# Kernel optimization log

Measured on AMD Instinct MI355X. Metric: run time of the kernel, lower is better.

The kernel has to match this reference:

```python
"""Hybrid decoder block: parallel gated merge (Griffin-style) of a causal multi-scale pooling mixer (PoolFormer-style) and an HGRN2 gated linear recurrence with state expansion, followed by a dense SwiGLU FFN.

Inputs:  x (BATCH, SEQ, D_MODEL) float32 plus per-layer parameters (leading DEPTH axis).
Output:  (BATCH, SEQ, D_MODEL), final RMSNorm applied.
"""
import jax, jax.numpy as jnp
from jax import lax

D_MODEL = 4096
BATCH = 1
SEQ = 8192
DEPTH = 1

EPS = 1e-6
POOL_WIDTH = D_MODEL // 2
POOL_WINDOWS = (2, 4, 8, 16)
N_POOL_GROUPS = len(POOL_WINDOWS)
POOL_GROUP = POOL_WIDTH // N_POOL_GROUPS
HGRN_WIDTH = D_MODEL // 2
HGRN_HEAD_DIM = 128
HGRN_HEADS = HGRN_WIDTH // HGRN_HEAD_DIM
CHUNK = 64
D_FF = -(-8 * D_MODEL // (3 * 256)) * 256
N_IN = POOL_WIDTH + 4 * HGRN_WIDTH + 2 * D_MODEL
SPLITS = (POOL_WIDTH,
          POOL_WIDTH + HGRN_WIDTH,
          POOL_WIDTH + 2 * HGRN_WIDTH,
          POOL_WIDTH + 3 * HGRN_WIDTH,
          POOL_WIDTH + 4 * HGRN_WIDTH,
          POOL_WIDTH + 4 * HGRN_WIDTH + D_MODEL)


def rms_norm(x, w):
    xf = x.astype(jnp.float32)
    y = xf * lax.rsqrt(jnp.mean(xf * xf, axis=-1, keepdims=True) + EPS)
    return (y * w.astype(jnp.float32)).astype(x.dtype)


def causal_multiscale_pool(z):
    """z: (B,T,POOL_WIDTH) -> (B,T,N_POOL_GROUPS,POOL_GROUP) float32.
    Group g: mean over trailing window POOL_WINDOWS[g] (positions max(0,t-w+1)..t, pad excluded) minus z_t."""
    B, T, _ = z.shape
    zf = z.astype(jnp.float32).reshape(B, T, N_POOL_GROUPS, POOL_GROUP)
    cs = jnp.concatenate([jnp.zeros((B, 1, N_POOL_GROUPS, POOL_GROUP), jnp.float32),
                          jnp.cumsum(zf, axis=1)], axis=1)
    t = jnp.arange(T)
    outs = []
    for gi, w in enumerate(POOL_WINDOWS):
        start = jnp.maximum(t + 1 - w, 0)
        window_sum = cs[:, 1:, gi] - cs[:, start, gi]
        count = (t + 1 - start).astype(jnp.float32)[None, :, None]
        outs.append(window_sum / count)
    pooled = jnp.stack(outs, axis=2)
    return pooled - zf


def hgrn2_chunkwise(q, k, v, log_f):
    """q,k,log_f: (B,T,H,DK); v: (B,T,H,DV), float32.
    S_t = diag(f_t) S_{t-1} + k_t v_t^T,  o_t = S_t^T q_t, with k_t = 1 - f_t. Returns (B,T,H,DV)."""
    B, T, H, DK = q.shape
    DV = v.shape[-1]
    n = T // CHUNK

    def to_chunks(a):
        return a.reshape(B, n, CHUNK, H, a.shape[-1]).transpose(1, 0, 3, 2, 4)

    qc, kc, vc, gc = to_chunks(q), to_chunks(k), to_chunks(v), to_chunks(log_f)
    causal = jnp.tril(jnp.ones((CHUNK, CHUNK), dtype=bool))[:, :, None]

    def step(S, inp):
        qb, kb, vb, gb = inp
        b = jnp.cumsum(gb, axis=2)
        diff = b[:, :, :, None, :] - b[:, :, None, :, :]
        decay = jnp.exp(jnp.where(causal, diff, -jnp.inf))
        scores = jnp.einsum('bhtk,bhtsk,bhsk->bhts', qb, decay, kb)
        o_intra = jnp.einsum('bhts,bhsv->bhtv', scores, vb)
        o_inter = jnp.einsum('bhtk,bhkv->bhtv', qb * jnp.exp(b), S)
        b_end = b[:, :, -1:, :]
        k_dec = kb * jnp.exp(b_end - b)
        S_new = jnp.exp(b_end[:, :, 0, :])[..., None] * S + jnp.einsum('bhsk,bhsv->bhkv', k_dec, vb)
        return S_new, o_intra + o_inter

    S0 = jnp.zeros((B, H, DK, DV), jnp.float32)
    _, ys = lax.scan(step, S0, (qc, kc, vc, gc))
    return ys.transpose(1, 0, 3, 2, 4).reshape(B, T, H, DV)


def setup_inputs(seed: int = 0) -> dict:
    key = jax.random.key(seed)
    ks = jax.random.split(key, 16)
    f32 = jnp.float32

    def dense(k, shape, fan_in):
        return jax.random.normal(k, shape, f32) * (fan_in ** -0.5)

    def gain(k, shape):
        return 1.0 + 0.02 * jax.random.normal(k, shape, f32)

    L = DEPTH
    return {
        "x": jax.random.normal(ks[0], (BATCH, SEQ, D_MODEL), f32),
        "g_mix": gain(ks[1], (L, D_MODEL)),
        "w_in": dense(ks[2], (L, D_MODEL, N_IN), D_MODEL),
        "w_pool_group": dense(ks[3], (L, N_POOL_GROUPS, POOL_GROUP, POOL_GROUP), POOL_GROUP),
        "pool_scale": gain(ks[4], (L, POOL_WIDTH)),
        "lb_param": 0.5 * jax.random.normal(ks[5], (L + 1, HGRN_WIDTH), f32),
        "hgrn_norm": gain(ks[6], (L, HGRN_WIDTH)),
        "w_up_pool": dense(ks[7], (L, POOL_WIDTH, D_MODEL), POOL_WIDTH),
        "w_up_hgrn": dense(ks[8], (L, HGRN_WIDTH, D_MODEL), HGRN_WIDTH),
        "w_out": dense(ks[9], (L, D_MODEL, D_MODEL), D_MODEL),
        "g_ffn": gain(ks[10], (L, D_MODEL)),
        "w_ffn_gate": dense(ks[11], (L, D_MODEL, D_FF), D_MODEL),
        "w_ffn_up": dense(ks[12], (L, D_MODEL, D_FF), D_MODEL),
        "w_ffn_down": dense(ks[13], (L, D_FF, D_MODEL), D_FF),
        "g_final": gain(ks[14], (D_MODEL,)),
    }


def reference(x, g_mix, w_in, w_pool_group, pool_scale, lb_param, hgrn_norm,
              w_up_pool, w_up_hgrn, w_out, g_ffn, w_ffn_gate, w_ffn_up, w_ffn_down, g_final):
    B, T, _ = x.shape
    f32 = jnp.float32
    lower_bounds = jnp.cumsum(jax.nn.softmax(lb_param.astype(f32), axis=0), axis=0)

    def heads(a):
        return a.reshape(B, T, HGRN_HEADS, HGRN_HEAD_DIM)

    h = x
    for l in range(DEPTH):
        u = rms_norm(h, g_mix[l])
        proj = u @ w_in[l]
        z_pool, q, f_logit, i_in, o_gate, gate_a, gate_b = jnp.split(proj, SPLITS, axis=-1)

        pooled = causal_multiscale_pool(z_pool).astype(x.dtype)
        y_pool = jnp.einsum('btng,nge->btne', pooled, w_pool_group[l])
        y_pool = (y_pool * pool_scale[l].reshape(N_POOL_GROUPS, POOL_GROUP)).reshape(B, T, POOL_WIDTH)

        lb = lower_bounds[l]
        f = lb + (1.0 - lb) * jax.nn.sigmoid(f_logit.astype(f32))
        k = 1.0 - f
        log_f = jnp.log(f)
        qh = jax.nn.silu(q.astype(f32))
        o = hgrn2_chunkwise(heads(qh), heads(k), heads(i_in.astype(f32)), heads(log_f))
        o = rms_norm(o, hgrn_norm[l].reshape(HGRN_HEADS, HGRN_HEAD_DIM))
        y_hgrn = (o.reshape(B, T, HGRN_WIDTH) * jax.nn.silu(o_gate.astype(f32))).astype(x.dtype)

        merged = (jax.nn.sigmoid(gate_a) * (y_pool @ w_up_pool[l])
                  + jax.nn.sigmoid(gate_b) * (y_hgrn @ w_up_hgrn[l]))
        h = h + merged @ w_out[l]

        v = rms_norm(h, g_ffn[l])
        h = h + (jax.nn.silu(v @ w_ffn_gate[l]) * (v @ w_ffn_up[l])) @ w_ffn_down[l]

    return rms_norm(h, g_final)
```

## Files before the change

kernel.hip:

```cpp
#include <hip/hip_runtime.h>
#include <cstdio>
#include <cstdint>

#ifndef PROBE_DUP
#define PROBE_DUP -1
#endif
#ifndef PROBE_REPS
#define PROBE_REPS 1
#endif
#ifndef MK_N_LAUNCHES
#define MK_N_LAUNCHES 1
#endif

namespace pg8 {
#define PG8_LAS __attribute__((address_space(3)))
typedef unsigned short bf16_t;
typedef short bf16x8 __attribute__((ext_vector_type(8)));
typedef float f32x4 __attribute__((ext_vector_type(4)));
typedef unsigned u32x4 __attribute__((ext_vector_type(4)));
typedef unsigned u32x2 __attribute__((ext_vector_type(2)));
constexpr int BM = 256, BK = 64, HALF = 128, HTB = HALF * BK * 2  , STAGE_BYTES = 8 * HTB, NXCD = 8, WGM = 8;

__host__ __device__ __forceinline__ int lds_byte(int r, int c) { const int st = (r >> 4) * 2 + (c >> 5), rr = r & 15, cc = c & 31, ob = rr * 64 + cc * 2; return st * 1024 + (ob ^ (((ob >> 9) & 1) << 5)); }
__host__ __device__ __forceinline__ void stage_rc(int b, int& R, int& C) { const int st = b / 1024, sb = b % 1024, swz = sb ^ (((sb >> 9) & 1) << 5); R = (st >> 1) * 16 + swz / 64; C = (st & 1) * 32 + (swz % 64) / 2; }
// ... 330 lines not shown
    static constexpr bool PERM = true;
    float* X; const bf16* GT;
    __device__ __forceinline__ void operator()(const f32x4 (&acc)[2][2][4][2], const Unit& u, int wr, int wc, int fr, int fq) const {
        const int row0 = u.pm * BM + wr * 64 + fr, col0 = u.pn * BM + wc * 32 + 8 * fq;
#pragma unroll
        for (int ai = 0; ai < 2; ++ai)
#pragma unroll
            for (int m = 0; m < 4; ++m) { const size_t ro = (size_t)(row0 + ai * HALF + m * 16) * D + col0;
#pragma unroll
                for (int bj = 0; bj < 2; ++bj) { const pg8::u32x4 gw = *(const pg8::u32x4*)(GT + ro + bj * HALF);
                    f32x4 v0 = acc[ai][bj][m][0], v1 = acc[ai][bj][m][1];
                    v0[0] *= bf_lo(gw.x); v0[1] *= bf_hi(gw.x); v0[2] *= bf_lo(gw.y); v0[3] *= bf_hi(gw.y);
                    v1[0] *= bf_lo(gw.z); v1[1] *= bf_hi(gw.z); v1[2] *= bf_lo(gw.w); v1[3] *= bf_hi(gw.w);
                    *(f32x4*)(X + ro + bj * HALF) = v0; *(f32x4*)(X + ro + bj * HALF + 4) = v1; } }
    }
};
struct EpiGateAddBf16 {
    static constexpr bool PERM = true;
    const float* X; const bf16* GT; bf16* O;
    __device__ __forceinline__ void operator()(const f32x4 (&acc)[2][2][4][2], const Unit& u, int wr, int wc, int fr, int fq) const {
        const int row0 = u.pm * BM + wr * 64 + fr, col0 = u.pn * BM + wc * 32 + 8 * fq;
#pragma unroll
        for (int ai = 0; ai < 2; ++ai)
#pragma unroll
            for (int m = 0; m < 4; ++m) { const size_t ro = (size_t)(row0 + ai * HALF + m * 16) * D + col0;
#pragma unroll
                for (int bj = 0; bj < 2; ++bj) { const pg8::u32x4 gw = *(const pg8::u32x4*)(GT + ro + bj * HALF);
                    const f32x4 x0 = *(const f32x4*)(X + ro + bj * HALF), x1 = *(const f32x4*)(X + ro + bj * HALF + 4);
                    f32x4 v0 = acc[ai][bj][m][0], v1 = acc[ai][bj][m][1];
                    v0[0] = x0[0] + v0[0] * bf_lo(gw.x); v0[1] = x0[1] + v0[1] * bf_hi(gw.x); v0[2] = x0[2] + v0[2] * bf_lo(gw.y); v0[3] = x0[3] + v0[3] * bf_hi(gw.y);
                    v1[0] = x1[0] + v1[0] * bf_lo(gw.z); v1[1] = x1[1] + v1[1] * bf_hi(gw.z); v1[2] = x1[2] + v1[2] * bf_lo(gw.w); v1[3] = x1[3] + v1[3] * bf_hi(gw.w);
                    pg8::u32x4 w; w.x = cvt_pk_bf16(v0[0], v0[1]); w.y = cvt_pk_bf16(v0[2], v0[3]); w.z = cvt_pk_bf16(v1[0], v1[1]); w.w = cvt_pk_bf16(v1[2], v1[3]);
                    *(pg8::u32x4*)(O + ro + bj * HALF) = w; } }
    }
};
template <bool WITH_HB> struct EpiResid {
    static constexpr bool PERM = true;
    const float* R; float* H; bf16* HB; const float* gain; float* SSQ;
    __device__ __forceinline__ void operator()(const f32x4 (&acc)[2][2][4][2], const Unit& u, int wr, int wc, int fr, int fq) const {
        const int row0 = u.pm * BM + wr * 64 + fr, col0 = u.pn * BM + wc * 32 + 8 * fq;
        f32x4 gv[2][2];
        if (WITH_HB) {
#pragma unroll
            for (int bj = 0; bj < 2; ++bj)
#pragma unroll
                for (int n = 0; n < 2; ++n) gv[bj][n] = *(const f32x4*)(gain + col0 + bj * HALF + 4 * n);
        }
#pragma unroll
        for (int ai = 0; ai < 2; ++ai)
#pragma unroll
            for (int m = 0; m < 4; ++m) { const int row = row0 + ai * HALF + m * 16; const size_t ro = (size_t)row * D + col0; float ss = 0.f;
#pragma unroll
                for (int bj = 0; bj < 2; ++bj) {
                    const f32x4 h0 = *(const f32x4*)(R + ro + bj * HALF) + acc[ai][bj][m][0], h1 = *(const f32x4*)(R + ro + bj * HALF + 4) + acc[ai][bj][m][1];
                    ss += (h0[0] * h0[0] + h0[1] * h0[1]) + (h0[2] * h0[2] + h0[3] * h0[3]) + (h1[0] * h1[0] + h1[1] * h1[1]) + (h1[2] * h1[2] + h1[3] * h1[3]);
                    *(f32x4*)(H + ro + bj * HALF) = h0; *(f32x4*)(H + ro + bj * HALF + 4) = h1;
                    if (WITH_HB) { const f32x4 a0 = h0 * gv[bj][0], a1 = h1 * gv[bj][1];
                        pg8::u32x4 w; w.x = cvt_pk_bf16(a0[0], a0[1]); w.y = cvt_pk_bf16(a0[2], a0[3]); w.z = cvt_pk_bf16(a1[0], a1[1]); w.w = cvt_pk_bf16(a1[2], a1[3]);
                        *(pg8::u32x4*)(HB + ro + bj * HALF) = w; }
                }
                ss += __shfl_xor(ss, 16); ss += __shfl_xor(ss, 32);
                if (fq == 0) SSQ[(size_t)(u.pn * 4 + wc) * T + row] = ss;
            }
    }
};
struct EpiNull {
    static constexpr bool PERM = true;
    __device__ __forceinline__ void operator()(const f32x4 (&acc)[2][2][4][2], const Unit&, int, int, int, int) const {
#pragma unroll
        for (int ai = 0; ai < 2; ++ai)
#pragma unroll
            for (int bj = 0; bj < 2; ++bj)
#pragma unroll
                for (int m = 0; m < 4; ++m)
#pragma unroll
                    for (int n = 0; n < 2; ++n) asm volatile("" :: "v"(acc[ai][bj][m][n]));
    }
};
struct EpiSwiGLU {
    static constexpr bool PERM = true;
    bf16* O; const LAS float* RS; int pm_lo;
    __device__ __forceinline__ void operator()(const f32x4 (&acc)[2][2][4][2], const Unit& u, int wr, int wc, int fr, int fq) const {
        const int row0 = u.pm * BM + wr * 64 + fr, col0 = u.pn * HALF + wc * 32 + 8 * fq;
#pragma unroll
        for (int ai = 0; ai < 2; ++ai)
#pragma unroll
            for (int m = 0; m < 4; ++m) { const int row = row0 + ai * HALF + m * 16; const float r = RS[row - pm_lo * BM];
                float o[8];
#pragma unroll
                for (int n = 0; n < 2; ++n)
#pragma unroll
                    for (int j = 0; j < 4; ++j) { const float gt = acc[ai][0][m][n][j] * r, up = acc[ai][1][m][n][j] * r; o[4 * n + j] = fsilu(gt) * up; }
                pg8::u32x4 w; w.x = cvt_pk_bf16(o[0], o[1]); w.y = cvt_pk_bf16(o[2], o[3]); w.z = cvt_pk_bf16(o[4], o[5]); w.w = cvt_pk_bf16(o[6], o[7]);
                *(pg8::u32x4*)(O + (size_t)row * DFF + col0) = w; }
    }
};

struct Frame {
    LAS unsigned char* lds;
    volatile LAS unsigned* MISC;
    gu32* ctl;
    int tid, lane, wave;
    int vcu, G;
};
__device__ __forceinline__ float wave_sum(float v) {
#pragma unroll
    for (int o = 1; o < 64; o <<= 1) v += __shfl_xor(v, o);
    return v;
}
__device__ __forceinline__ void p0_transpose_item(const float* W, int N, bf16* WT, int ldt, int rowmode, LAS float* scr, int kb, int nb, int lane) {
    const int k0 = 64 * kb, n0 = 32 * nb;
    const int lk = lane >> 3, ln = (lane & 7) * 4;
#pragma unroll
    for (int i = 0; i < 8; ++i) { const int kk = 8 * i + lk; const f32x4 v = *(const GAS f32x4*)(W + (size_t)(k0 + kk) * N + n0 + ln);
        scr[kk * 33 + ln] = v[0]; scr[kk * 33 + ln + 1] = v[1]; scr[kk * 33 + ln + 2] = v[2]; scr[kk * 33 + ln + 3] = v[3]; }
    LDS_WAIT(); asm volatile("" ::: "memory");
    const int c = lane & 7;
#pragma unroll
    for (int j = 0; j < 4; ++j) { const int n = (lane >> 3) + 8 * j; const LAS float* s = scr + (8 * c) * 33 + n;
        v4u o; o.x = pk2(s[0 * 33], s[1 * 33]); o.y = pk2(s[2 * 33], s[3 * 33]); o.z = pk2(s[4 * 33], s[5 * 33]); o.w = pk2(s[6 * 33], s[7 * 33]);
        const int ng = n0 + n; const int row = rowmode == 0 ? ng : ((ng >> 7) * 256 + (rowmode == 2 ? 128 : 0) + (ng & 127));
        *(GAS v4u*)(WT + (size_t)row * ldt + k0 + 8 * c) = o; }
    LDS_WAIT(); asm volatile("" ::: "memory");
}
__device__ __forceinline__ void p0_transpose_matrix(const float* W, int K, int N, bf16* WT, int ldt, int rowmode, LAS float* scr, int gw, int NGW, int lane) {
    const int nblk = N / 32, nitems = (K / 64) * nblk;
    for (int it = gw; it < nitems; it += NGW) p0_transpose_item(W, N, WT, ldt, rowmode, scr, it / nblk, it % nblk, lane);
}

template <int W>
__device__ __forceinline__ void pool_item(const bf16* Z, bf16* P, int t4, int c8) {
    v4u rows[W + 3];
#pragma unroll
    for (int i = 0; i < W + 3; ++i) { const int t = t4 - (W - 1) + i; rows[i] = (t >= 0) ? *(const GAS v4u*)(Z + (size_t)t * PW + c8) : (v4u){0u, 0u, 0u, 0u}; }
    float s[8];
#pragma unroll
    for (int j = 0; j < 8; ++j) s[j] = 0.f;
#pragma unroll
    for (int i = 0; i < W - 1; ++i) { const v4u q = rows[i];
        s[0] += pg8::bf_lo(q.x); s[1] += pg8::bf_hi(q.x); s[2] += pg8::bf_lo(q.y); s[3] += pg8::bf_hi(q.y); s[4] += pg8::bf_lo(q.z); s[5] += pg8::bf_hi(q.z); s[6] += pg8::bf_lo(q.w); s[7] += pg8::bf_hi(q.w); }
#pragma unroll
    for (int r = 0; r < 4; ++r) {
        const v4u q = rows[W - 1 + r]; const float z[8] = {pg8::bf_lo(q.x), pg8::bf_hi(q.x), pg8::bf_lo(q.y), pg8::bf_hi(q.y), pg8::bf_lo(q.z), pg8::bf_hi(q.z), pg8::bf_lo(q.w), pg8::bf_hi(q.w)};
#pragma unroll
        for (int j = 0; j < 8; ++j) s[j] += z[j];
        const int t = t4 + r; const float inv = 1.0f / (float)(t + 1 < W ? t + 1 : W);
        v4u o; o.x = pk2(s[0] * inv - z[0], s[1] * inv - z[1]); o.y = pk2(s[2] * inv - z[2], s[3] * inv - z[3]); o.z = pk2(s[4] * inv - z[4], s[5] * inv - z[5]); o.w = pk2(s[6] * inv - z[6], s[7] * inv - z[7]);
        *(GAS v4u*)(P + (size_t)t * PW + c8) = o;
        const v4u d = rows[r];
        s[0] -= pg8::bf_lo(d.x); s[1] -= pg8::bf_hi(d.x); s[2] -= pg8::bf_lo(d.y); s[3] -= pg8::bf_hi(d.y); s[4] -= pg8::bf_lo(d.z); s[5] -= pg8::bf_hi(d.z); s[6] -= pg8::bf_lo(d.w); s[7] -= pg8::bf_hi(d.w);
    }
}

constexpr int HG_QA = 0, HG_KA = HG_QA + 8704, HG_KDT = HG_KA + 8704, HG_VT = HG_KDT + 10240, HG_ST = HG_VT + 10240, HG_P = HG_ST + 34816, HG_OCT = HG_P + 2560, HG_DEC = HG_OCT + 2048, HG_SSQ = HG_DEC + 512, HG_END = HG_SSQ + 1024;
static_assert(HG_END <= RING_BYTES, "HGRN LDS map");
typedef short bf16x8_t __attribute__((ext_vector_type(8)));
template <bool FULL>
__device__ __forceinline__ void hgrn_pass(LAS unsigned char* lds, int h, int sc, const bf16* QS, const bf16* Gl, const bf16* KK, const bf16* Vv, const bf16* OG, const float* hnorm,
                                          float* Ubuf, float* Dtot, const float* Sin, bf16* YH, int tid, int lane, int w) {
    const int k = tid & 127, ro = tid >> 7, fr = lane & 15, q = lane >> 4;
    LAS bf16* QA = (LAS bf16*)(lds + HG_QA); LAS bf16* KA = (LAS bf16*)(lds + HG_KA); LAS bf16* KDT = (LAS bf16*)(lds + HG_KDT); LAS bf16* VT = (LAS bf16*)(lds + HG_VT);
    LAS bf16* ST = (LAS bf16*)(lds + HG_ST); LAS bf16* Pm = (LAS bf16*)(lds + HG_P); LAS float* OCT = (LAS float*)(lds + HG_OCT); LAS float* DEC = (LAS float*)(lds + HG_DEC); LAS float* SSQ = (LAS float*)(lds + HG_SSQ);
    const size_t item = (size_t)(h * 16 + sc);
    f32x4 S[8];
#pragma unroll
    for (int kb = 0; kb < 8; ++kb) {
        if (FULL) {
#pragma unroll
            for (int r = 0; r < 4; ++r) S[kb][r] = Sin[(item << 14) + (size_t)(16 * kb + 4 * q + r) * 128 + 16 * w + fr];
        } else S[kb] = (f32x4){0.f, 0.f, 0.f, 0.f};
    }
    if (FULL) { for (int i = tid; i < 32 * 40; i += 512) Pm[i] = 0; }
    const size_t cb = (size_t)h * HD;
    const int t00 = sc * 512;
    const float hn = FULL ? hnorm[h * HD + 16 * w + fr] : 0.f;
    float btot = 0.f;
    unsigned short cg[8], ck[8], cv[8], cq[8], ng[8], nk[8], nv[8], nq[8], og[8];
#pragma unroll
    for (int j = 0; j < 8; ++j) { const size_t ro_ = (size_t)(t00 + 8 * ro + j) * HW + cb + k; cg[j] = Gl[ro_]; ck[j] = KK[ro_]; cv[j] = Vv[ro_]; cq[j] = FULL ? QS[ro_] : (unsigned short)0; }
#pragma unroll
    for (int j = 0; j < 8; ++j) { const size_t ro_ = (size_t)(t00 + 32 + 8 * ro + j) * HW + cb + k; ng[j] = Gl[ro_]; nk[j] = KK[ro_]; nv[j] = Vv[ro_]; nq[j] = FULL ? QS[ro_] : (unsigned short)0; }
    if (FULL) {
#pragma unroll
        for (int tb = 0; tb < 2; ++tb)
#pragma unroll
            for (int r = 0; r < 4; ++r) og[tb * 4 + r] = OG[(size_t)(t00 + 16 * tb + 4 * q + r) * HW + cb + 16 * w + fr];
    }
#pragma unroll 1
    for (int blk = 0; blk < 16; ++blk) {
        const int t0 = t00 + 32 * blk;
        unsigned short mg[8], mk[8], mv[8], mq[8], nog[8];
        { const int tp = (blk < 14 ? t0 + 64 : t0);
#pragma unroll
          for (int j = 0; j < 8; ++j) { const size_t ro_ = (size_t)(tp + 8 * ro + j) * HW + cb + k; mg[j] = Gl[ro_]; mk[j] = KK[ro_]; mv[j] = Vv[ro_]; mq[j] = FULL ? QS[ro_] : (unsigned short)0; } }
        if (FULL) { const int tp = (blk < 15 ? t0 + 32 : t0);
#pragma unroll
            for (int tb = 0; tb < 2; ++tb)
#pragma unroll
                for (int r = 0; r < 4; ++r) nog[tb * 4 + r] = OG[(size_t)(tp + 16 * tb + 4 * q + r) * HW + cb + 16 * w + fr];
        }
        float c[8]; c[0] = bf2f(cg[0]);
#pragma unroll
        for (int j = 1; j < 8; ++j) c[j] = c[j - 1] + bf2f(cg[j]);
        OCT[ro * 128 + k] = c[7];
        __syncthreads();
        const float o0 = OCT[k], o1 = OCT[128 + k], o2 = OCT[256 + k], o3 = OCT[384 + k];
        const float off = (ro > 0 ? o0 : 0.f) + (ro > 1 ? o1 : 0.f) + (ro > 2 ? o2 : 0.f); const float b32 = (o0 + o1) + (o2 + o3);
        btot += b32;
        { unsigned kdw[4], vw[4];
#pragma unroll
          for (int j = 0; j < 8; j += 2) {
              const float b0 = off + c[j], b1 = off + c[j + 1]; const float k0 = bf2f(ck[j]), k1 = bf2f(ck[j + 1]);
              kdw[j >> 1] = pk2(k0 * __expf(b32 - b0), k1 * __expf(b32 - b1)); vw[j >> 1] = (unsigned)cv[j] | ((unsigned)cv[j + 1] << 16);
              if (FULL) { const float e0 = __expf(b0), e1 = __expf(b1); const float i0 = __expf(fminf(-b0, 80.f)), i1 = __expf(fminf(-b1, 80.f));
                  QA[(8 * ro + j) * 136 + k] = (bf16)f2bf(bf2f(cq[j]) * e0); QA[(8 * ro + j + 1) * 136 + k] = (bf16)f2bf(bf2f(cq[j + 1]) * e1);
                  KA[(8 * ro + j) * 136 + k] = (bf16)f2bf(k0 * i0); KA[(8 * ro + j + 1) * 136 + k] = (bf16)f2bf(k1 * i1); }
          }
          *(LAS v4u*)(KDT + k * 40 + 8 * ro) = (v4u){kdw[0], kdw[1], kdw[2], kdw[3]};
          *(LAS v4u*)(VT + k * 40 + 8 * ro) = (v4u){vw[0], vw[1], vw[2], vw[3]}; }
        if (ro == 0) DEC[k] = __expf(b32);
        if (FULL) {
#pragma unroll
            for (int kb = 0; kb < 8; ++kb) { v2u wv; wv.x = pk2(S[kb][0], S[kb][1]); wv.y = pk2(S[kb][2], S[kb][3]); *(LAS v2u*)(ST + (16 * w + fr) * 136 + 16 * kb + 4 * q) = wv; }
        }
        __syncthreads();
        f32x4 oacc[2] = {(f32x4){0.f, 0.f, 0.f, 0.f}, (f32x4){0.f, 0.f, 0.f, 0.f}};
        const bf16x8_t bV = *(const LAS bf16x8_t*)(VT + (16 * w + fr) * 40 + 8 * q);
        if (FULL) {
            if (w < 3) {
                const int tb = w > 0 ? 1 : 0, sb = w > 1 ? 1 : 0; f32x4 pa = (f32x4){0.f, 0.f, 0.f, 0.f};
#pragma unroll
                for (int kk = 0; kk < 4; ++kk) { const bf16x8_t a = *(const LAS bf16x8_t*)(QA + (16 * tb + fr) * 136 + 32 * kk + 8 * q); const bf16x8_t b = *(const LAS bf16x8_t*)(KA + (16 * sb + fr) * 136 + 32 * kk + 8 * q);
                    pa = __builtin_amdgcn_mfma_f32_16x16x32_bf16(a, b, pa, 0, 0, 0); }
#pragma unroll
                for (int r = 0; r < 4; ++r) { const int t = 16 * tb + 4 * q + r, s_ = 16 * sb + fr; Pm[t * 40 + s_] = (bf16)f2bf(s_ <= t ? pa[r] : 0.f); }
            }
#pragma unroll
            for (int tb = 0; tb < 2; ++tb)
#pragma unroll
                for (int kk = 0; kk < 4; ++kk) { const bf16x8_t a = *(const LAS bf16x8_t*)(QA + (16 * tb + fr) * 136 + 32 * kk + 8 * q); const bf16x8_t b = *(const LAS bf16x8_t*)(ST + (16 * w + fr) * 136 + 32 * kk + 8 * q);
                    oacc[tb] = __builtin_amdgcn_mfma_f32_16x16x32_bf16(a, b, oacc[tb], 0, 0, 0); }
        }
#pragma unroll
        for (int kb = 0; kb < 8; ++kb) { const f32x4 d4 = *(const LAS f32x4*)(DEC + 16 * kb + 4 * q); const bf16x8_t a = *(const LAS bf16x8_t*)(KDT + (16 * kb + fr) * 40 + 8 * q);
            S[kb] = __builtin_amdgcn_mfma_f32_16x16x32_bf16(a, bV, S[kb] * d4, 0, 0, 0); }
        if (FULL) {
            __syncthreads();
#pragma unroll
            for (int tb = 0; tb < 2; ++tb) { const bf16x8_t a = *(const LAS bf16x8_t*)(Pm + (16 * tb + fr) * 40 + 8 * q); oacc[tb] = __builtin_amdgcn_mfma_f32_16x16x32_bf16(a, bV, oacc[tb], 0, 0, 0); }
#pragma unroll
            for (int tb = 0; tb < 2; ++tb)
#pragma unroll
                for (int r = 0; r < 4; ++r) { float ss = oacc[tb][r] * oacc[tb][r]; ss += __shfl_xor(ss, 1); ss += __shfl_xor(ss, 2); ss += __shfl_xor(ss, 4); ss += __shfl_xor(ss, 8);
                    if (fr == 0) SSQ[(16 * tb + 4 * q + r) * 8 + w] = ss; }
            __syncthreads();
#pragma unroll
            for (int tb = 0; tb < 2; ++tb)
#pragma unroll
                for (int r = 0; r < 4; ++r) { const int t = 16 * tb + 4 * q + r; const f32x4 p0 = *(const LAS f32x4*)(SSQ + t * 8), p1 = *(const LAS f32x4*)(SSQ + t * 8 + 4);
                    const float tot = ((p0[0] + p0[1]) + (p0[2] + p0[3])) + ((p1[0] + p1[1]) + (p1[2] + p1[3])); const float rinv = 1.0f / sqrtf(tot * (1.0f / HD) + EPS);
                    YH[(size_t)(t0 + t) * HW + cb + 16 * w + fr] = (bf16)f2bf(oacc[tb][r] * rinv * hn * bf2f(og[tb * 4 + r])); }
        }
#pragma unroll
        for (int j = 0; j < 8; ++j) { cg[j] = ng[j]; ck[j] = nk[j]; cv[j] = nv[j]; cq[j] = nq[j]; ng[j] = mg[j]; nk[j] = mk[j]; nv[j] = mv[j]; nq[j] = mq[j]; if (FULL) og[j] = nog[j]; }
    }
    if (!FULL) {
#pragma unroll
        for (int kb = 0; kb < 8; ++kb)
#pragma unroll
            for (int r = 0; r < 4; ++r) Ubuf[(item << 14) + (size_t)(16 * kb + 4 * q + r) * 128 + 16 * w + fr] = S[kb][r];
        if (ro == 0) Dtot[item * 128 + k] = __expf(btot);
    }
    __syncthreads();
}

struct Args { const float* in[15]; float* out; unsigned char* ws; int ph_lo, ph_hi, li, pad; };

__global__ void __launch_bounds__(NWAVES * 64, 2) fwd(Args args) {
    extern __shared__ __attribute__((aligned(16))) unsigned char lds[];
    Frame F;
    F.lds = (LAS unsigned char*)lds;
    F.MISC = (volatile LAS unsigned*)(F.lds + MISC_OFF);
    F.tid = threadIdx.x; F.lane = F.tid & 63; F.wave = __builtin_amdgcn_readfirstlane(F.tid >> 6);
    F.G = gridDim.x; { const int bx = blockIdx.x; F.vcu = (F.G % 8 == 0) ? (bx % 8) * (F.G / 8) + bx / 8 : bx; }
    unsigned char* ws = args.ws;
    F.ctl = (gu32*)(ws + WS_CTL);
    const float* x = args.in[0]; const float* g_mix = args.in[1]; const float* w_in = args.in[2]; const float* w_pg = args.in[3]; const float* pool_scale = args.in[4];
    const float* lb_param = args.in[5]; const float* hgrn_norm = args.in[6]; const float* w_up_pool = args.in[7]; const float* w_up_hgrn = args.in[8]; const float* w_out = args.in[9];
    const float* g_ffn = args.in[10]; const float* w_gate = args.in[11]; const float* w_up = args.in[12]; const float* w_down = args.in[13]; const float* g_final = args.in[14];
    float* out = args.out;
    bf16* WinT = (bf16*)(ws + WS_WIN); bf16* WpgT = (bf16*)(ws + WS_WPG); bf16* WupT = (bf16*)(ws + WS_WUP); bf16* WuhT = (bf16*)(ws + WS_WUH); bf16* WoT = (bf16*)(ws + WS_WO);
    bf16* WguT = (bf16*)(ws + WS_WGU); bf16* WdT = (bf16*)(ws + WS_WD);
    bf16* U = (bf16*)(ws + WS_U); bf16* MG = U;
    bf16* Zb = (bf16*)(ws + WS_Z); bf16* QSb = (bf16*)(ws + WS_QS); bf16* Gb = (bf16*)(ws + WS_G); bf16* KKb = (bf16*)(ws + WS_KK); bf16* Vb = (bf16*)(ws + WS_V); bf16* OGb = (bf16*)(ws + WS_OG);
    bf16* GAb = (bf16*)(ws + WS_GA); bf16* GBb = (bf16*)(ws + WS_GB); bf16* ACT = (bf16*)(ws + WS_ACT);
    bf16* Pb = (bf16*)(ws + WS_P); bf16* YP = (bf16*)(ws + WS_YP); bf16* YH = (bf16*)(ws + WS_YH); bf16* H1B = (bf16*)(ws + WS_H1B);
    float* HU = (float*)(ws + WS_HU); float* HS = (float*)(ws + WS_HS); float* HDt = (float*)(ws + WS_HD); float* SSQ1 = (float*)(ws + WS_SSQ1); float* SSQ2 = (float*)(ws + WS_SSQ2); float* RS1 = (float*)(ws + WS_RS1);

    for (int u = F.tid; u < (LDS_BYTES - LDSCTL_OFF) / 4; u += NWAVES * 64) ((LAS unsigned*)(F.lds + LDSCTL_OFF))[u] = 0u;
    __syncthreads();
    XcdBarrier bar; bar.bar = (unsigned*)(F.ctl + 4096); bar.x = 0; bar.st = nullptr;
    if (N_LAUNCHES == 1) bar = xcd_barrier_post((unsigned*)(F.ctl + 4096), F.MISC + 8);
#define GRID_BAR() do { if (N_LAUNCHES == 1) xcd_barrier(bar); } while (0)
    const int lo = args.ph_lo, hi = args.ph_hi;
#define IN(k) (lo <= (k) && (k) < hi)
#define BOTH(k) (IN(k) && IN((k) + 1))
    const int gw = F.vcu * NWAVES + F.wave, NGW = F.G * NWAVES;
    const int gt = F.vcu * (NWAVES * 64) + F.tid, NGT = F.G * NWAVES * 64;

    if (IN(0)) {
        LAS float* scr = (LAS float*)(F.lds + RING_OFF + F.wave * 16384);
        p0_transpose_matrix(w_in, D, NIN, WinT, D, 0, scr, gw, NGW, F.lane);
#pragma unroll 1
        for (int gi = 0; gi < 4; ++gi) p0_transpose_matrix(w_pg + (size_t)gi * 512 * 512, 512, 512, WpgT + (size_t)gi * 512 * 512, 512, 0, scr, gw, NGW, F.lane);
        p0_transpose_matrix(w_up_pool, PW, D, WupT, PW, 0, scr, gw, NGW, F.lane);
        p0_transpose_matrix(w_up_hgrn, HW, D, WuhT, HW, 0, scr, gw, NGW, F.lane);
        p0_transpose_matrix(w_out, D, D, WoT, D, 0, scr, gw, NGW, F.lane);
        p0_transpose_matrix(w_gate, D, DFF, WguT, D, 1, scr, gw, NGW, F.lane);
        p0_transpose_matrix(w_up, D, DFF, WguT, D, 2, scr, gw, NGW, F.lane);
        p0_transpose_matrix(w_down, DFF, D, WdT, DFF, 0, scr, gw, NGW, F.lane);
        for (int m = gw; m < T; m += NGW) {
            const GAS f32x4* xr = (const GAS f32x4*)(x + (size_t)m * D) + F.lane; const GAS f32x4* gr = (const GAS f32x4*)g_mix + F.lane;
            f32x4 v[16]; float s = 0.f;
#pragma unroll
            for (int j = 0; j < 16; ++j) { v[j] = xr[64 * j]; s += (v[j][0] * v[j][0] + v[j][1] * v[j][1]) + (v[j][2] * v[j][2] + v[j][3] * v[j][3]); }
            const float r = 1.0f / sqrtf(wave_sum(s) * (1.0f / D) + EPS);
            GAS v2u* o8 = (GAS v2u*)(U + (size_t)m * D) + F.lane;
#pragma unroll
            for (int j = 0; j < 16; ++j) { const f32x4 gg = gr[64 * j]; v2u w; w.x = pk2(v[j][0] * r * gg[0], v[j][1] * r * gg[1]); w.y = pk2(v[j][2] * r * gg[2], v[j][3] * r * gg[3]); o8[64 * j] = w; }
        }
        if (BOTH(0)) GRID_BAR();
    }
    if (IN(1)) {
        pg8::Gemm g{U, WinT, T, NIN, D, D, D, 0, 0}; pg8::StaticOrder S; S.init(T, NIN, F.G, (int)blockIdx.x);
        EpiProj E{Zb, lb_param};
        pg8::gemm_phase<EpiProj, pg8::StaticOrder, true, true>(F.lds + RING_OFF, g, S, E);
        if (BOTH(1)) GRID_BAR();
    }
    if (IN(2)) {
        for (int it = gw; it < (T / 4) * 4; it += NGW) {
            const int t4 = (it >> 2) * 4, gi = it & 3, c8 = gi * 512 + F.lane * 8;
            if (gi == 0) pool_item<2>(Zb, Pb, t4, c8); else if (gi == 1) pool_item<4>(Zb, Pb, t4, c8); else if (gi == 2) pool_item<8>(Zb, Pb, t4, c8); else pool_item<16>(Zb, Pb, t4, c8);
        }
        for (int b = F.vcu; b < NH * 16; b += F.G)
            hgrn_pass<false>(F.lds + RING_OFF, b >> 4, b & 15, QSb, Gb, KKb, Vb, OGb, hgrn_norm, HU, HDt, HS, YH, F.tid, F.lane, F.wave);
        if (BOTH(2)) GRID_BAR();
    }
    if (IN(3)) {
        pg8::Gemm g{Pb, WpgT, T, PW, 512, PW, 512, 1, 512}; pg8::StaticOrder S; S.init(T, PW, F.G, (int)blockIdx.x);
        EpiScaleBf16 E{YP, PW, pool_scale};
        pg8::gemm_phase<EpiScaleBf16, pg8::StaticOrder, true, true>(F.lds + RING_OFF, g, S, E);
        for (int e = gt; e < NH * HD * HD; e += NGT) {
            const int h = e >> 14, kv = e & 16383, k = kv >> 7; float Sc = 0.f;
#pragma unroll
            for (int sc = 0; sc < 16; ++sc) { const size_t it = (size_t)(h * 16 + sc); HS[(it << 14) + kv] = Sc; Sc = HDt[it * 128 + k] * Sc + HU[(it << 14) + kv]; }
        }
        if (BOTH(3)) GRID_BAR();
    }
    if (IN(4)) {
        for (int b = F.vcu; b < NH * 16; b += F.G)
            hgrn_pass<true>(F.lds + RING_OFF, b >> 4, b & 15, QSb, Gb, KKb, Vb, OGb, hgrn_norm, HU, HDt, HS, YH, F.tid, F.lane, F.wave);
        { pg8::Gemm g{YP, WupT, T, D, PW, PW, PW, 0, 0}; pg8::StaticOrder S; S.init(T, D, F.G, (int)blockIdx.x);
          EpiGateF32 E{out, GAb};
          pg8::gemm_phase<EpiGateF32, pg8::StaticOrder, true, true>(F.lds + RING_OFF, g, S, E); }
        if (BOTH(4)) GRID_BAR();
    }
    if (IN(5)) {
        { pg8::Gemm g{YH, WuhT, T, D, HW, HW, HW, 0, 0}; pg8::StaticOrder S; S.init(T, D, F.G, (int)blockIdx.x);
          EpiGateAddBf16 E{out, GBb, MG};
          pg8::gemm_phase<EpiGateAddBf16, pg8::StaticOrder, true, true>(F.lds + RING_OFF, g, S, E); }
        if (BOTH(5)) GRID_BAR();
    }
    if (IN(6)) {
        pg8::Gemm g{MG, WoT, T, D, D, D, D, 0, 0}; pg8::StaticOrder S; S.init(T, D, F.G, (int)blockIdx.x);
        EpiResid<true> E{x, out, H1B, g_ffn, SSQ1};
        pg8::gemm_phase<EpiResid<true>, pg8::StaticOrder, true, true>(F.lds + RING_OFF, g, S, E);
        if (BOTH(6)) GRID_BAR();
    }
    if (IN(7)) {
    }
    if (IN(8)) {
        pg8::Gemm g{H1B, WguT, T, 2 * DFF, D, D, D, 0, 0}; pg8::StaticOrder S; S.init(T, 2 * DFF, F.G, (int)blockIdx.x);
        LAS float* rsl = (LAS float*)(F.lds + RS_OFF);
        { pg8::Unit u0; int pm_lo = 1 << 30, pm_hi = -1;
          for (int i = 0; S.next(i, u0); ++i) { pm_lo = u0.pm < pm_lo ? u0.pm : pm_lo; pm_hi = u0.pm > pm_hi ? u0.pm : pm_hi; }
          for (int pmx = pm_lo; pmx <= pm_hi && pmx < pm_lo + RS_PANELS; ++pmx)
              for (int r = F.tid; r < 256; r += NWAVES * 64) { float sq = 0.f;
#pragma unroll 8
                  for (int p = 0; p < 64; ++p) sq += SSQ1[(size_t)p * T + pmx * 256 + r];
                  rsl[(pmx - pm_lo) * 256 + r] = 1.0f / sqrtf(sq * (1.0f / D) + EPS); }
          __syncthreads();
          EpiSwiGLU E{ACT, rsl, pm_lo};
          pg8::gemm_phase<EpiSwiGLU, pg8::StaticOrder, true, true>(F.lds + RING_OFF, g, S, E); }
        if (BOTH(8)) GRID_BAR();
    }
    if (IN(9)) {
        pg8::Gemm g{ACT, WdT, T, D, DFF, DFF, DFF, 0, 0}; pg8::StaticOrder S; S.init(T, D, F.G, (int)blockIdx.x);
        EpiResid<false> E{out, out, nullptr, nullptr, SSQ2};
        pg8::gemm_phase<EpiResid<false>, pg8::StaticOrder, true, true>(F.lds + RING_OFF, g, S, E);
        if (BOTH(9)) GRID_BAR();
    }
    if (IN(10)) {
        for (int m = gw; m < T; m += NGW) {
            const float r = 1.0f / sqrtf(wave_sum(SSQ2[(size_t)F.lane * T + m]) * (1.0f / D) + EPS);
            GAS f32x4* orow = (GAS f32x4*)(out + (size_t)m * D) + F.lane; const GAS f32x4* gr = (const GAS f32x4*)g_final + F.lane;
#pragma unroll
            for (int j = 0; j < 16; ++j) { const f32x4 v = orow[64 * j]; const f32x4 gg = gr[64 * j]; orow[64 * j] = v * r * gg; }
        }
    }
#if PROBE_DUP >= 11
    if (IN(11)) {
        pg8::Gemm g{U, WinT, T, NIN, D, D, D, 0, 0}; pg8::StaticOrder S; S.init(T, NIN, F.G, (int)blockIdx.x);
        EpiNull E{};
        pg8::gemm_phase<EpiNull, pg8::StaticOrder, true, true>(F.lds + RING_OFF, g, S, E);
    }
    if (IN(12)) {
        pg8::Gemm g{ACT, WdT, T, D, DFF, DFF, DFF, 0, 0}; pg8::StaticOrder S; S.init(T, D, F.G, (int)blockIdx.x);
        EpiNull E{};
        pg8::gemm_phase<EpiNull, pg8::StaticOrder, true, true>(F.lds + RING_OFF, g, S, E);
    }
#endif
#undef IN
#undef BOTH
#undef GRID_BAR
}

extern "C" void kernel_launch(void* const* d_in, const int* in_sizes, int n_in, void* d_out, int out_size, void* d_ws, size_t ws_size, hipStream_t stream) {
    static int grid = 0;
    if (grid == 0) {
        if (n_in != 15 || in_sizes[0] != T * D || out_size != T * D || ws_size < WS_END) { fprintf(stderr, "kernel_launch: unexpected shapes: n_in %d in0 %d out %d ws %zu (need %zu)\n", n_in, n_in > 0 ? in_sizes[0] : -1, out_size, ws_size, (size_t)WS_END); grid = -1; return; }
        int dev = 0, cus = 0, per_cu = 0;
        if (hipGetDevice(&dev) != hipSuccess || hipDeviceGetAttribute(&cus, hipDeviceAttributeMultiprocessorCount, dev) != hipSuccess) { grid = -1; return; }
        if (hipFuncSetAttribute((const void*)fwd, hipFuncAttributeMaxDynamicSharedMemorySize, LDS_BYTES) != hipSuccess) { fprintf(stderr, "kernel_launch: hipFuncSetAttribute failed\n"); grid = -1; return; }
        if (hipOccupancyMaxActiveBlocksPerMultiprocessor(&per_cu, (const void*)fwd, NWAVES * 64, LDS_BYTES) != hipSuccess || per_cu < 1) fprintf(stderr, "kernel_launch: occupancy query says %d\n", per_cu);
        (void)hipGetLastError();
        grid = cus;
    }
    if (grid < 0) return;
    if (hipMemsetAsync((char*)d_ws + WS_CTL, 0, CTL_ZERO_BYTES, stream) != hipSuccess) return;
    Args a{};
    for (int i = 0; i < 15; ++i) a.in[i] = (const float*)d_in[i];
    a.out = (float*)d_out; a.ws = (unsigned char*)d_ws;
    for (int li = 0; li < N_LAUNCHES; ++li) {
        a.ph_lo = (N_LAUNCHES == NPHASE) ? li : 0; a.ph_hi = (N_LAUNCHES == NPHASE) ? li + 1 : NPHASE; a.li = li;
        hipLaunchKernelGGL(fwd, dim3(grid), dim3(NWAVES * 64), LDS_BYTES, stream, a);
        const hipError_t le = hipPeekAtLastError();
        if (le != hipSuccess) { fprintf(stderr, "kernel_launch: launch %d failed: %s\n", li, hipGetErrorName(le)); break; }
    }
    if (N_LAUNCHES == NPHASE && PROBE_DUP >= 0) {
        a.ph_lo = PROBE_DUP; a.ph_hi = PROBE_DUP + 1; a.li = 0;
        for (int rep = 0; rep < PROBE_REPS; ++rep) hipLaunchKernelGGL(fwd, dim3(grid), dim3(NWAVES * 64), LDS_BYTES, stream, a);
    }
}
```

Before: 3.805 ms.

## Stage HGRN chunk inputs through LDS with coalesced vector loads and buffered output

Result: no change. 3.730 ms (-2.0%).

```diff
diff --git a/kernel.hip b/kernel.hip
--- a/kernel.hip
+++ b/kernel.hip
@@ -506,15 +506,26 @@
     }
 }
 
-constexpr int HG_QA = 0, HG_KA = HG_QA + 8704, HG_KDT = HG_KA + 8704, HG_VT = HG_KDT + 10240, HG_ST = HG_VT + 10240, HG_P = HG_ST + 34816, HG_OCT = HG_P + 2560, HG_DEC = HG_OCT + 2048, HG_SSQ = HG_DEC + 512, HG_END = HG_SSQ + 1024;
+constexpr int HG_QA = 0, HG_KA = HG_QA + 8704, HG_KDT = HG_KA + 8704, HG_VT = HG_KDT + 10240, HG_ST = HG_VT + 10240, HG_P = HG_ST + 34816, HG_OCT = HG_P + 2560, HG_DEC = HG_OCT + 2048, HG_SSQ = HG_DEC + 512,
+              HG_RAW = HG_SSQ + 1024  , HG_YT = HG_RAW + 5 * 8192, HG_END = HG_YT + 8192;
 static_assert(HG_END <= RING_BYTES, "HGRN LDS map");
 typedef short bf16x8_t __attribute__((ext_vector_type(8)));
-template <bool FULL>
+__device__ __forceinline__ float dpp_xor_sum16(float x) {
+    int v = __builtin_bit_cast(int, x);
+    x += __builtin_bit_cast(float, __builtin_amdgcn_update_dpp(0, v, 0xB1, 0xF, 0xF, true)); v = __builtin_bit_cast(int, x);
+    x += __builtin_bit_cast(float, __builtin_amdgcn_update_dpp(0, v, 0x4E, 0xF, 0xF, true)); v = __builtin_bit_cast(int, x);
+    x += __builtin_bit_cast(float, __builtin_amdgcn_update_dpp(0, v, 0x141, 0xF, 0xF, true)); v = __builtin_bit_cast(int, x);
+    x += __builtin_bit_cast(float, __builtin_amdgcn_update_dpp(0, v, 0x140, 0xF, 0xF, true));
+    return x;
+}
+template <bool FULL, int VAR = 0>
 __device__ __forceinline__ void hgrn_pass(LAS unsigned char* lds, int h, int sc, const bf16* QS, const bf16* Gl, const bf16* KK, const bf16* Vv, const bf16* OG, const float* hnorm,
                                           float* Ubuf, float* Dtot, const float* Sin, bf16* YH, int tid, int lane, int w) {
     const int k = tid & 127, ro = tid >> 7, fr = lane & 15, q = lane >> 4;
+    const int lt = tid >> 4, lc = tid & 15;
     LAS bf16* QA = (LAS bf16*)(lds + HG_QA); LAS bf16* KA = (LAS bf16*)(lds + HG_KA); LAS bf16* KDT = (LAS bf16*)(lds + HG_KDT); LAS bf16* VT = (LAS bf16*)(lds + HG_VT);
     LAS bf16* ST = (LAS bf16*)(lds + HG_ST); LAS bf16* Pm = (LAS bf16*)(lds + HG_P); LAS float* OCT = (LAS float*)(lds + HG_OCT); LAS float* DEC = (LAS float*)(lds + HG_DEC); LAS float* SSQ = (LAS float*)(lds + HG_SSQ);
+    LAS bf16* RG = (LAS bf16*)(lds + HG_RAW); LAS bf16* RK = RG + 4096; LAS bf16* RV = RG + 8192; LAS bf16* RQ = RG + 12288; LAS bf16* RO = RG + 16384; LAS bf16* YT = (LAS bf16*)(lds + HG_YT);
     const size_t item = (size_t)(h * 16 + sc);
     f32x4 S[8];
 #pragma unroll
@@ -529,59 +540,54 @@
     const int t00 = sc * 512;
     const float hn = FULL ? hnorm[h * HD + 16 * w + fr] : 0.f;
     float btot = 0.f;
-    unsigned short cg[8], ck[8], cv[8], cq[8], ng[8], nk[8], nv[8], nq[8], og[8];
-#pragma unroll
-    for (int j = 0; j < 8; ++j) { const size_t ro_ = (size_t)(t00 + 8 * ro + j) * HW + cb + k; cg[j] = Gl[ro_]; ck[j] = KK[ro_]; cv[j] = Vv[ro_]; cq[j] = FULL ? QS[ro_] : (unsigned short)0; }
-#pragma unroll
-    for (int j = 0; j < 8; ++j) { const size_t ro_ = (size_t)(t00 + 32 + 8 * ro + j) * HW + cb + k; ng[j] = Gl[ro_]; nk[j] = KK[ro_]; nv[j] = Vv[ro_]; nq[j] = FULL ? QS[ro_] : (unsigned short)0; }
-    if (FULL) {
-#pragma unroll
-        for (int tb = 0; tb < 2; ++tb)
-#pragma unroll
-            for (int r = 0; r < 4; ++r) og[tb * 4 + r] = OG[(size_t)(t00 + 16 * tb + 4 * q + r) * HW + cb + 16 * w + fr];
-    }
+    const size_t goff = (size_t)(t00 + lt) * HW + cb + 8 * lc;
+    v4u rg = *(const GAS v4u*)(Gl + goff), rk = *(const GAS v4u*)(KK + goff), rv = *(const GAS v4u*)(Vv + goff), rq = (v4u){0u, 0u, 0u, 0u}, rog = (v4u){0u, 0u, 0u, 0u};
+    if (FULL) { rq = *(const GAS v4u*)(QS + goff); rog = *(const GAS v4u*)(OG + goff); }
+    *(LAS v4u*)(RG + tid * 8) = rg; *(LAS v4u*)(RK + tid * 8) = rk; *(LAS v4u*)(RV + tid * 8) = rv; if (FULL) { *(LAS v4u*)(RQ + tid * 8) = rq; *(LAS v4u*)(RO + tid * 8) = rog; }
+    { const size_t g1 = goff + (size_t)32 * HW; rg = *(const GAS v4u*)(Gl + g1); rk = *(const GAS v4u*)(KK + g1); rv = *(const GAS v4u*)(Vv + g1); if (FULL) { rq = *(const GAS v4u*)(QS + g1); rog = *(const GAS v4u*)(OG + g1); } }
+    __syncthreads();
 #pragma unroll 1
     for (int blk = 0; blk < 16; ++blk) {
         const int t0 = t00 + 32 * blk;
-        unsigned short mg[8], mk[8], mv[8], mq[8], nog[8];
-        { const int tp = (blk < 14 ? t0 + 64 : t0);
-#pragma unroll
-          for (int j = 0; j < 8; ++j) { const size_t ro_ = (size_t)(tp + 8 * ro + j) * HW + cb + k; mg[j] = Gl[ro_]; mk[j] = KK[ro_]; mv[j] = Vv[ro_]; mq[j] = FULL ? QS[ro_] : (unsigned short)0; } }
-        if (FULL) { const int tp = (blk < 15 ? t0 + 32 : t0);
-#pragma unroll
-            for (int tb = 0; tb < 2; ++tb)
-#pragma unroll
-                for (int r = 0; r < 4; ++r) nog[tb * 4 + r] = OG[(size_t)(tp + 16 * tb + 4 * q + r) * HW + cb + 16 * w + fr];
-        }
-        float c[8]; c[0] = bf2f(cg[0]);
-#pragma unroll
-        for (int j = 1; j < 8; ++j) c[j] = c[j - 1] + bf2f(cg[j]);
+        float c[8]; c[0] = bf2f(RG[(8 * ro) * 128 + k]);
+#pragma unroll
+        for (int j = 1; j < 8; ++j) c[j] = c[j - 1] + bf2f(RG[(8 * ro + j) * 128 + k]);
         OCT[ro * 128 + k] = c[7];
         __syncthreads();
+        if (FULL && blk > 0 && !(VAR & 1)) *(GAS v4u*)(YH + goff + (size_t)(32 * (blk - 1)) * HW) = *(const LAS v4u*)(YT + tid * 8);
         const float o0 = OCT[k], o1 = OCT[128 + k], o2 = OCT[256 + k], o3 = OCT[384 + k];
         const float off = (ro > 0 ? o0 : 0.f) + (ro > 1 ? o1 : 0.f) + (ro > 2 ? o2 : 0.f); const float b32 = (o0 + o1) + (o2 + o3);
         btot += b32;
         { unsigned kdw[4], vw[4];
 #pragma unroll
           for (int j = 0; j < 8; j += 2) {
-              const float b0 = off + c[j], b1 = off + c[j + 1]; const float k0 = bf2f(ck[j]), k1 = bf2f(ck[j + 1]);
-              kdw[j >> 1] = pk2(k0 * __expf(b32 - b0), k1 * __expf(b32 - b1)); vw[j >> 1] = (unsigned)cv[j] | ((unsigned)cv[j + 1] << 16);
-              if (FULL) { const float e0 = __expf(b0), e1 = __expf(b1); const float i0 = __expf(fminf(-b0, 80.f)), i1 = __expf(fminf(-b1, 80.f));
-                  QA[(8 * ro + j) * 136 + k] = (bf16)f2bf(bf2f(cq[j]) * e0); QA[(8 * ro + j + 1) * 136 + k] = (bf16)f2bf(bf2f(cq[j + 1]) * e1);
+              const float b0 = off + c[j], b1 = off + c[j + 1]; const float k0 = bf2f(RK[(8 * ro + j) * 128 + k]), k1 = bf2f(RK[(8 * ro + j + 1) * 128 + k]);
+              kdw[j >> 1] = pk2(k0 * __expf(b32 - b0), k1 * __expf(b32 - b1)); vw[j >> 1] = (unsigned)RV[(8 * ro + j) * 128 + k] | ((unsigned)RV[(8 * ro + j + 1) * 128 + k] << 16);
+              if (FULL && !(VAR & 8)) { const float e0 = __expf(b0), e1 = __expf(b1); const float i0 = __expf(fminf(-b0, 80.f)), i1 = __expf(fminf(-b1, 80.f));
+                  QA[(8 * ro + j) * 136 + k] = (bf16)f2bf(bf2f(RQ[(8 * ro + j) * 128 + k]) * e0); QA[(8 * ro + j + 1) * 136 + k] = (bf16)f2bf(bf2f(RQ[(8 * ro + j + 1) * 128 + k]) * e1);
                   KA[(8 * ro + j) * 136 + k] = (bf16)f2bf(k0 * i0); KA[(8 * ro + j + 1) * 136 + k] = (bf16)f2bf(k1 * i1); }
           }
           *(LAS v4u*)(KDT + k * 40 + 8 * ro) = (v4u){kdw[0], kdw[1], kdw[2], kdw[3]};
           *(LAS v4u*)(VT + k * 40 + 8 * ro) = (v4u){vw[0], vw[1], vw[2], vw[3]}; }
         if (ro == 0) DEC[k] = __expf(b32);
+        unsigned short og[8];
         if (FULL) {
 #pragma unroll
             for (int kb = 0; kb < 8; ++kb) { v2u wv; wv.x = pk2(S[kb][0], S[kb][1]); wv.y = pk2(S[kb][2], S[kb][3]); *(LAS v2u*)(ST + (16 * w + fr) * 136 + 16 * kb + 4 * q) = wv; }
+#pragma unroll
+            for (int tb = 0; tb < 2; ++tb)
+#pragma unroll
+                for (int r = 0; r < 4; ++r) og[tb * 4 + r] = RO[(16 * tb + 4 * q + r) * 128 + 16 * w + fr];
         }
         __syncthreads();
+        if (blk < 15) {
+            *(LAS v4u*)(RG + tid * 8) = rg; *(LAS v4u*)(RK + tid * 8) = rk; *(LAS v4u*)(RV + tid * 8) = rv; if (FULL) { *(LAS v4u*)(RQ + tid * 8) = rq; *(LAS v4u*)(RO + tid * 8) = rog; }
+            if (blk < 14) { const size_t g2 = goff + (size_t)(32 * (blk + 2)) * HW; rg = *(const GAS v4u*)(Gl + g2); rk = *(const GAS v4u*)(KK + g2); rv = *(const GAS v4u*)(Vv + g2); if (FULL) { rq = *(const GAS v4u*)(QS + g2); rog = *(const GAS v4u*)(OG + g2); } }
+        }
         f32x4 oacc[2] = {(f32x4){0.f, 0.f, 0.f, 0.f}, (f32x4){0.f, 0.f, 0.f, 0.f}};
         const bf16x8_t bV = *(const LAS bf16x8_t*)(VT + (16 * w + fr) * 40 + 8 * q);
         if (FULL) {
-            if (w < 3) {
+            if (w < 3 && !(VAR & 2)) {
                 const int tb = w > 0 ? 1 : 0, sb = w > 1 ? 1 : 0; f32x4 pa = (f32x4){0.f, 0.f, 0.f, 0.f};
 #pragma unroll
                 for (int kk = 0; kk < 4; ++kk) { const bf16x8_t a = *(const LAS bf16x8_t*)(QA + (16 * tb + fr) * 136 + 32 * kk + 8 * q); const bf16x8_t b = *(const LAS bf16x8_t*)(KA + (16 * sb + fr) * 136 + 32 * kk + 8 * q);
@@ -589,6 +595,7 @@
 #pragma unroll
                 for (int r = 0; r < 4; ++r) { const int t = 16 * tb + 4 * q + r, s_ = 16 * sb + fr; Pm[t * 40 + s_] = (bf16)f2bf(s_ <= t ? pa[r] : 0.f); }
             }
+            if (!(VAR & 4))
 #pragma unroll
             for (int tb = 0; tb < 2; ++tb)
 #pragma unroll
@@ -598,26 +605,32 @@
 #pragma unroll
         for (int kb = 0; kb < 8; ++kb) { const f32x4 d4 = *(const LAS f32x4*)(DEC + 16 * kb + 4 * q); const bf16x8_t a = *(const LAS bf16x8_t*)(KDT + (16 * kb + fr) * 40 + 8 * q);
             S[kb] = __builtin_amdgcn_mfma_f32_16x16x32_bf16(a, bV, S[kb] * d4, 0, 0, 0); }
+        __syncthreads();
         if (FULL) {
+#pragma unroll
+            for (int tb = 0; tb < 2; ++tb) { const bf16x8_t a = *(const LAS bf16x8_t*)(Pm + (16 * tb + fr) * 40 + 8 * q); oacc[tb] = __builtin_amdgcn_mfma_f32_16x16x32_bf16(a, bV, oacc[tb], 0, 0, 0); }
+            if (VAR & 1) { asm volatile("" :: "v"(oacc[0]), "v"(oacc[1])); } else {
+            float ssv[8];
+#pragma unroll
+            for (int tb = 0; tb < 2; ++tb)
+#pragma unroll
+                for (int r = 0; r < 4; ++r) ssv[tb * 4 + r] = dpp_xor_sum16(oacc[tb][r] * oacc[tb][r]);
+            if (fr == 0) {
+#pragma unroll
+                for (int tb = 0; tb < 2; ++tb)
+#pragma unroll
+                    for (int r = 0; r < 4; ++r) SSQ[(16 * tb + 4 * q + r) * 8 + w] = ssv[tb * 4 + r]; }
             __syncthreads();
 #pragma unroll
-            for (int tb = 0; tb < 2; ++tb) { const bf16x8_t a = *(const LAS bf16x8_t*)(Pm + (16 * tb + fr) * 40 + 8 * q); oacc[tb] = __builtin_amdgcn_mfma_f32_16x16x32_bf16(a, bV, oacc[tb], 0, 0, 0); }
-#pragma unroll
             for (int tb = 0; tb < 2; ++tb)
 #pragma unroll
-                for (int r = 0; r < 4; ++r) { float ss = oacc[tb][r] * oacc[tb][r]; ss += __shfl_xor(ss, 1); ss += __shfl_xor(ss, 2); ss += __shfl_xor(ss, 4); ss += __shfl_xor(ss, 8);
-                    if (fr == 0) SSQ[(16 * tb + 4 * q + r) * 8 + w] = ss; }
-            __syncthreads();
-#pragma unroll
-            for (int tb = 0; tb < 2; ++tb)
-#pragma unroll
                 for (int r = 0; r < 4; ++r) { const int t = 16 * tb + 4 * q + r; const f32x4 p0 = *(const LAS f32x4*)(SSQ + t * 8), p1 = *(const LAS f32x4*)(SSQ + t * 8 + 4);
-                    const float tot = ((p0[0] + p0[1]) + (p0[2] + p0[3])) + ((p1[0] + p1[1]) + (p1[2] + p1[3])); const float rinv = 1.0f / sqrtf(tot * (1.0f / HD) + EPS);
-                    YH[(size_t)(t0 + t) * HW + cb + 16 * w + fr] = (bf16)f2bf(oacc[tb][r] * rinv * hn * bf2f(og[tb * 4 + r])); }
-        }
-#pragma unroll
-        for (int j = 0; j < 8; ++j) { cg[j] = ng[j]; ck[j] = nk[j]; cv[j] = nv[j]; cq[j] = nq[j]; ng[j] = mg[j]; nk[j] = mk[j]; nv[j] = mv[j]; nq[j] = mq[j]; if (FULL) og[j] = nog[j]; }
-    }
+                    const float tot = ((p0[0] + p0[1]) + (p0[2] + p0[3])) + ((p1[0] + p1[1]) + (p1[2] + p1[3])); const float rinv = __builtin_amdgcn_rsqf(tot * (1.0f / HD) + EPS);
+                    YT[t * 128 + 16 * w + fr] = (bf16)f2bf(oacc[tb][r] * rinv * hn * bf2f(og[tb * 4 + r])); }
+            }
+        }
+    }
+    if (FULL && !(VAR & 1)) { __syncthreads(); *(GAS v4u*)(YH + goff + (size_t)(32 * 15) * HW) = *(const LAS v4u*)(YT + tid * 8); }
     if (!FULL) {
 #pragma unroll
         for (int kb = 0; kb < 8; ++kb)
@@ -773,6 +786,10 @@
         EpiNull E{};
         pg8::gemm_phase<EpiNull, pg8::StaticOrder, true, true>(F.lds + RING_OFF, g, S, E);
     }
+    if (IN(14)) { for (int b = F.vcu; b < NH * 16; b += F.G) hgrn_pass<true>(F.lds + RING_OFF, b >> 4, b & 15, QSb, Gb, KKb, Vb, OGb, hgrn_norm, HU, HDt, HS, YH, F.tid, F.lane, F.wave); }
+    if (IN(15)) { for (int b = F.vcu; b < NH * 16; b += F.G) hgrn_pass<false>(F.lds + RING_OFF, b >> 4, b & 15, QSb, Gb, KKb, Vb, OGb, hgrn_norm, HU, HDt, HS, YH, F.tid, F.lane, F.wave); }
+    if (IN(16)) { for (int it = gw; it < (T / 4) * 4; it += NGW) { const int t4 = (it >> 2) * 4, gi = it & 3, c8 = gi * 512 + F.lane * 8;
+            if (gi == 0) pool_item<2>(Zb, Pb, t4, c8); else if (gi == 1) pool_item<4>(Zb, Pb, t4, c8); else if (gi == 2) pool_item<8>(Zb, Pb, t4, c8); else pool_item<16>(Zb, Pb, t4, c8); } }
 #endif
 #undef IN
 #undef BOTH
```
